# Performance work log

Measured on AMD Instinct MI355X. Metric: run time of the kernel, lower is better.

The kernel has to match this reference:

```python
import jax, jax.numpy as jnp
from jax import lax
import numpy as np

D_MODEL = 2048
BATCH = 4
SEQ = 2048
DEPTH = 2
DEC_BATCH = 32
DEC_SEQ = 4
PAST_LEN = 8192

H_A = 8
DK_A = 128
DV_A = 128
QK_A = H_A * DK_A
V_A = H_A * DV_A
CONV_K = 4
CONV_CH = 2 * QK_A + V_A
GDN_CHUNK = 64
DIL_GROUPS = ((128, 1), (512, 4), (2048, 16))
N_GROUPS = len(DIL_GROUPS)
H_G = 4
HD_B = 128
QKV_B = N_GROUPS * H_G * HD_B
OUT_B = H_G * HD_B
Q_BLOCK = 128
POOL_WINDOWS = (2, 4, 8, 16)
C_POOL = 1024
CG = C_POOL // len(POOL_WINDOWS)
POOL_HIST = max(POOL_WINDOWS) - 1
D_FF = ((8 * D_MODEL + 3 * 256 - 1) // (3 * 256)) * 256
EPS = 1e-6
L2_EPS = 1e-6
IN_SPLITS = (QK_A, QK_A, V_A, V_A, H_A, H_A, QKV_B, QKV_B, QKV_B, C_POOL, D_MODEL, D_MODEL, D_MODEL)
N_IN = sum(IN_SPLITS)


def _rms_norm(x, gain):
    xf = x.astype(jnp.float32)
    y = xf * lax.rsqrt(jnp.mean(xf * xf, axis=-1, keepdims=True) + EPS)
    return (y * gain.astype(jnp.float32)).astype(x.dtype)


def _split(x, sizes):
    cuts = [int(c) for c in np.cumsum(sizes)[:-1]]
    return jnp.split(x, cuts, axis=-1)


def _l2norm(x):
    return x * lax.rsqrt(jnp.sum(x * x, axis=-1, keepdims=True) + L2_EPS)


def _causal_conv(hist, u, w):
    T = u.shape[1]
    xp = jnp.concatenate([hist.astype(u.dtype), u], axis=1)
    out = xp[:, 0:T] * w[0]
    for j in range(1, CONV_K):
        out = out + xp[:, j:j + T] * w[j]
    return out, xp[:, -(CONV_K - 1):]


def _gdn_chunked(q, k, v, g, beta, s0, chunk):
    Bn, T, H, DK = q.shape
    DV = v.shape[-1]
    N = T // chunk

    def blocks(t):
        return t.reshape(Bn, N, chunk, H, t.shape[-1]).transpose(1, 0, 3, 2, 4)

    qc, kc, vc = blocks(q), blocks(k), blocks(v)
    gc = jnp.cumsum(g.reshape(Bn, N, chunk, H).transpose(1, 0, 3, 2), axis=-1)
    bc = beta.reshape(Bn, N, chunk, H).transpose(1, 0, 3, 2)
    incl = jnp.tril(jnp.ones((chunk, chunk), dtype=bool))
    strict = jnp.tril(jnp.ones((chunk, chunk), dtype=bool), k=-1)
    diff = gc[..., :, None] - gc[..., None, :]
    decay = jnp.where(incl, jnp.exp(jnp.where(incl, diff, 0.0)), 0.0)
    kb = kc * bc[..., None]
    lower = jnp.where(strict, jnp.einsum('nbhid,nbhjd->nbhij', kb, kc) * decay, 0.0)
    eye = jnp.eye(chunk, dtype=jnp.float32)
    tinv = lax.linalg.triangular_solve(eye + lower, jnp.broadcast_to(eye, lower.shape), left_side=True, lower=True)
    u = tinv @ (vc * bc[..., None])
    w = tinv @ (kb * jnp.exp(gc)[..., None])
    a_intra = jnp.where(incl, jnp.einsum('nbhid,nbhjd->nbhij', qc, kc) * decay, 0.0)

    def step(s, xs):
        qi, ki, ui, wi, gi, ai = xs
        v_new = ui - wi @ s
        o = (qi * jnp.exp(gi)[..., None]) @ s + ai @ v_new
        g_last = gi[..., -1]
        s = s * jnp.exp(g_last)[..., None, None] + jnp.einsum('bhcd,bhce->bhde', ki * jnp.exp(g_last[..., None] - gi)[..., None], v_new)
        return s, o

    s_final, o = lax.scan(step, s0, (qc, kc, u, w, gc, a_intra))
    o = o.transpose(1, 0, 3, 2, 4).reshape(Bn, T, H, DV)
    return o, s_final


def _dilated_group(q, k, v, q_idx, dil, n_back):
    dist = jnp.arange(n_back + 1) * dil
    idx = q_idx[:, None] - dist[None, :]
    valid = idx >= 0
    idx = jnp.maximum(idx, 0)
    kg = k[:, idx].astype(jnp.float32)
    vg = v[:, idx].astype(jnp.float32)
    s = jnp.einsum('bqhd,bqjhd->bqhj', q.astype(jnp.float32), kg) * (HD_B ** -0.5)
    s = jnp.where(valid[None, :, None, :], s, -jnp.inf)
    m = jnp.max(s, axis=-1)
    p = jnp.exp(s - m[..., None])
    return jnp.einsum('bqhj,bqjhd->bqhd', p, vg), m, jnp.sum(p, axis=-1)


def _dilated_mixture(qs, ks, vs, q_idxs):
    parts = [_dilated_group(q, k, v, qi, dil, win // dil)
             for q, k, v, qi, (win, dil) in zip(qs, ks, vs, q_idxs, DIL_GROUPS)]
    m_all = jnp.stack([pt[1] for pt in parts])
    e = jnp.exp(m_all - jnp.max(m_all, axis=0))
    num = sum(e[i][..., None] * parts[i][0] for i in range(N_GROUPS))
    den = sum(e[i] * parts[i][2] for i in range(N_GROUPS))
    return num / den[..., None]


def _dilated_prompt(q, k, v):
    Bn, S = q.shape[:2]
    nb = S // Q_BLOCK
    qb = q.reshape(Bn, nb, Q_BLOCK, N_GROUPS, H_G, HD_B).transpose(1, 0, 2, 3, 4, 5)
    k_g = [k[:, :, gi] for gi in range(N_GROUPS)]
    v_g = [v[:, :, gi] for gi in range(N_GROUPS)]

    def blk(args):
        i, qi = args
        q_idx = i * Q_BLOCK + jnp.arange(Q_BLOCK)
        return _dilated_mixture([qi[:, :, gi] for gi in range(N_GROUPS)], k_g, v_g, [q_idx] * N_GROUPS)

    o = lax.map(blk, (jnp.arange(nb), qb))
    return o.transpose(1, 0, 2, 3, 4).reshape(Bn, S, H_G, HD_B)


def _multiscale_pool(hist, u, pos):
    T = u.shape[1]
    xp = jnp.concatenate([hist.astype(u.dtype), u], axis=1)
    xf = xp.astype(jnp.float32)
    csum = jnp.concatenate([jnp.zeros_like(xf[:, :1]), jnp.cumsum(xf, axis=1)], axis=1)
    end = csum[:, POOL_HIST + 1:POOL_HIST + 1 + T]
    means = []
    for gi, win in enumerate(POOL_WINDOWS):
        ch = slice(gi * CG, (gi + 1) * CG)
        start = csum[:, POOL_HIST + 1 - win:POOL_HIST + 1 - win + T, ch]
        cnt = jnp.minimum(win, pos + 1).astype(jnp.float32)[None, :, None]
        means.append((end[..., ch] - start) / cnt)
    mixed = jnp.concatenate(means, axis=-1) - xf[:, POOL_HIST:]
    return mixed.astype(u.dtype), xp[:, -POOL_HIST:]


def _layer(x, lp, hist, prompt):
    (w_in, conv_w, a_log, dt_bias, gdn_gain, w_pool, pool_scale,
     w_br_a, w_br_b, w_br_c, w_out, w_gu, w_down,
     g_pre_mix, g_post_mix, g_pre_ffn, g_post_ffn) = lp
    conv_hist, s0, pool_hist, win_hists = hist
    Bn, T, _ = x.shape
    dt = x.dtype
    h = _rms_norm(x, g_pre_mix)
    (qa, ka, va, za, ba, aa, qb, kb, vb, uc, ga, gb, gc) = _split(h @ w_in, IN_SPLITS)

    qkv, conv_new = _causal_conv(conv_hist, jnp.concatenate([qa, ka, va], axis=-1), conv_w)
    qkv = jax.nn.silu(qkv).astype(jnp.float32)
    q, k, v = _split(qkv, (QK_A, QK_A, V_A))
    q = _l2norm(q.reshape(Bn, T, H_A, DK_A)) * (DK_A ** -0.5)
    k = _l2norm(k.reshape(Bn, T, H_A, DK_A))
    v = v.reshape(Bn, T, H_A, DV_A)
    beta = jax.nn.sigmoid(ba.astype(jnp.float32))
    g = -jnp.exp(a_log.astype(jnp.float32)) * jax.nn.softplus(aa.astype(jnp.float32) + dt_bias.astype(jnp.float32))
    chunk = GDN_CHUNK if prompt else T
    o, s_new = _gdn_chunked(q, k, v, g, beta, s0.astype(jnp.float32), chunk)
    o = o * lax.rsqrt(jnp.mean(o * o, axis=-1, keepdims=True) + EPS) * gdn_gain.astype(jnp.float32)
    o = o * jax.nn.silu(za.astype(jnp.float32).reshape(Bn, T, H_A, DV_A))
    out_a = o.reshape(Bn, T, V_A).astype(dt)

    qb = qb.reshape(Bn, T, N_GROUPS, H_G, HD_B)
    kb = kb.reshape(Bn, T, N_GROUPS, H_G, HD_B)
    vb = vb.reshape(Bn, T, N_GROUPS, H_G, HD_B)
    kv_new = [jnp.stack([kb[:, :, gi], vb[:, :, gi]], axis=2) for gi in range(N_GROUPS)]
    if prompt:
        ob = _dilated_prompt(qb, kb, vb)
        kv_all = kv_new
    else:
        kv_all = [jnp.concatenate([win_hists[gi].astype(dt), kv_new[gi]], axis=1) for gi in range(N_GROUPS)]
        q_idxs = [kv.shape[1] - T + jnp.arange(T) for kv in kv_all]
        ob = _dilated_mixture([qb[:, :, gi] for gi in range(N_GROUPS)],
                              [kv[:, :, 0] for kv in kv_all], [kv[:, :, 1] for kv in kv_all], q_idxs)
    win_new = [kv_all[gi][:, -win:] for gi, (win, _) in enumerate(DIL_GROUPS)]
    out_b = ob.reshape(Bn, T, OUT_B).astype(dt)

    pos = jnp.arange(T) + (0 if prompt else PAST_LEN)
    pooled, pool_new = _multiscale_pool(pool_hist, uc, pos)
    oc = jnp.einsum('btgc,gcd->btgd', pooled.reshape(Bn, T, len(POOL_WINDOWS), CG), w_pool).reshape(Bn, T, C_POOL) * pool_scale

    merged = (jax.nn.sigmoid(ga) * (out_a @ w_br_a)
              + jax.nn.sigmoid(gb) * (out_b @ w_br_b)
              + jax.nn.sigmoid(gc) * (oc @ w_br_c))
    x = x + _rms_norm(merged @ w_out, g_post_mix)

    gate, up = _split(_rms_norm(x, g_pre_ffn) @ w_gu, (D_FF, D_FF))
    x = x + _rms_norm((jax.nn.silu(gate) * up) @ w_down, g_post_ffn)
    return x, (win_new[0], win_new[1], win_new[2], s_new.astype(dt), conv_new, pool_new)


def setup_inputs(seed: int = 0) -> dict:
    key = jax.random.key(seed)
    ks = jax.random.split(key, 32)
    f32 = jnp.float32

    def nrm(k, shape, s=1.0):
        return jax.random.normal(k, shape, f32) * s

    wb = [min(win, PAST_LEN) for win, _ in DIL_GROUPS]
    return {
        'x_prompt': nrm(ks[0], (BATCH, SEQ, D_MODEL)),
        'x_sample': nrm(ks[1], (DEC_BATCH, DEC_SEQ, D_MODEL)),
        'cache_win1': nrm(ks[2], (DEPTH, DEC_BATCH, wb[0], 2, H_G, HD_B)),
        'cache_win2': nrm(ks[3], (DEPTH, DEC_BATCH, wb[1], 2, H_G, HD_B)),
        'cache_win3': nrm(ks[4], (DEPTH, DEC_BATCH, wb[2], 2, H_G, HD_B)),
        'state_gdn': nrm(ks[5], (DEPTH, DEC_BATCH, H_A, DK_A, DV_A), 0.1),
        'state_conv': nrm(ks[6], (DEPTH, DEC_BATCH, CONV_K - 1, CONV_CH)),
        'state_pool': nrm(ks[7], (DEPTH, DEC_BATCH, POOL_HIST, C_POOL)),
        'w_in': nrm(ks[8], (DEPTH, D_MODEL, N_IN), D_MODEL ** -0.5),
        'conv_w': nrm(ks[9], (DEPTH, CONV_K, CONV_CH), CONV_K ** -0.5),
        'a_log': jnp.log(jax.random.uniform(ks[10], (DEPTH, H_A), f32, 1.0, 16.0)),
        'dt_bias': jnp.log(jnp.expm1(jax.random.uniform(ks[11], (DEPTH, H_A), f32, 1e-3, 0.1))),
        'gdn_gain': 1.0 + nrm(ks[12], (DEPTH, DV_A), 0.02),
        'w_pool': nrm(ks[13], (DEPTH, len(POOL_WINDOWS), CG, CG), CG ** -0.5),
        'pool_scale': 1.0 + nrm(ks[14], (DEPTH, C_POOL), 0.02),
        'w_br_a': nrm(ks[15], (DEPTH, V_A, D_MODEL), V_A ** -0.5),
        'w_br_b': nrm(ks[16], (DEPTH, OUT_B, D_MODEL), OUT_B ** -0.5),
        'w_br_c': nrm(ks[17], (DEPTH, C_POOL, D_MODEL), C_POOL ** -0.5),
        'w_out': nrm(ks[18], (DEPTH, D_MODEL, D_MODEL), D_MODEL ** -0.5),
        'w_gu': nrm(ks[19], (DEPTH, D_MODEL, 2 * D_FF), D_MODEL ** -0.5),
        'w_down': nrm(ks[20], (DEPTH, D_FF, D_MODEL), D_FF ** -0.5),
        'g_pre_mix': 1.0 + nrm(ks[21], (DEPTH, D_MODEL), 0.02),
        'g_post_mix': 1.0 + nrm(ks[22], (DEPTH, D_MODEL), 0.02),
        'g_pre_ffn': 1.0 + nrm(ks[23], (DEPTH, D_MODEL), 0.02),
        'g_post_ffn': 1.0 + nrm(ks[24], (DEPTH, D_MODEL), 0.02),
    }


def reference(x_prompt, x_sample, cache_win1, cache_win2, cache_win3, state_gdn, state_conv, state_pool,
              w_in, conv_w, a_log, dt_bias, gdn_gain, w_pool, pool_scale, w_br_a, w_br_b, w_br_c,
              w_out, w_gu, w_down, g_pre_mix, g_post_mix, g_pre_ffn, g_post_ffn):
# ... rest of the reference not shown
```

## Files before the change

### kernel.hip

```cpp
#include <hip/hip_runtime.h>
#include <cstdio>
#include <cstdint>

#ifndef MK_ONE_LAUNCH
#define MK_ONE_LAUNCH 1
#endif

#define GAS __attribute__((address_space(1)))
#define CAS __attribute__((address_space(4)))
typedef const float* cfp_t;
#define LAS __attribute__((address_space(3)))
typedef unsigned short bf16;
typedef unsigned v4u __attribute__((ext_vector_type(4)));
typedef unsigned v2u __attribute__((ext_vector_type(2)));
typedef float f32x4 __attribute__((ext_vector_type(4)));
typedef float f32x2 __attribute__((ext_vector_type(2)));
typedef short bf16x8 __attribute__((ext_vector_type(8)));

constexpr int D = 2048, BATCH = 4, SEQ = 2048, DEPTH = 2, DB = 32, DS = 4;
constexpr int MP = BATCH * SEQ;
constexpr int MS = DB * DS;
constexpr int MV = MP + MS;
constexpr int MT = 8448;
constexpr int HA = 8, CONVCH = 3072;
// ... 191 lines not shown
__device__ __forceinline__ unsigned xb_add(unsigned* p, unsigned v) { return __hip_atomic_fetch_add(p, v, __ATOMIC_RELAXED, __HIP_MEMORY_SCOPE_AGENT); }
__device__ __forceinline__ unsigned xb_xcc_id() { return (unsigned)__builtin_amdgcn_s_getreg((3 << 11) | 20) & 0xFu; }
#define XB_SPIN(cond, bar) do { unsigned _sp = 0; while (cond) { __builtin_amdgcn_s_sleep(1); \
    if ((++_sp & 255u) == 0u) { if (xb_ld(&(bar)[XB_TMO])) break; if (_sp > XB_SPIN_CAP) { atomicAdd(&(bar)[XB_TMO], 1u); break; } } } } while (0)
struct XcdBarrier { unsigned* bar; unsigned x; volatile LAS unsigned* st; };
__device__ __forceinline__ XcdBarrier xcd_barrier_post(unsigned* bar, volatile LAS unsigned* st) {
    XcdBarrier b; b.bar = bar; b.x = xb_xcc_id(); b.st = st;
    if (threadIdx.x == 0) (void)xb_add(&bar[XB_XCNT(b.x)], 1u);
    return b;
}
__device__ __forceinline__ void xcd_barrier_complete(unsigned* bar, unsigned x, unsigned& nloc, unsigned& nx) {
    const unsigned G = gridDim.x * gridDim.y * gridDim.z;
    unsigned sum, cnt, mine, sp = 0u;
    for (;;) {
        sum = 0u; cnt = 0u; mine = 0u;
#pragma unroll
        for (unsigned j = 0; j < 16; ++j) { const unsigned c = xb_ld(&bar[XB_XCNT(j)]); sum += c; cnt += (c > 0u) ? 1u : 0u; mine = (j == x) ? c : mine; }
        if (sum == G) break;
        __builtin_amdgcn_s_sleep(1);
        if ((++sp & 255u) == 0u) { if (xb_ld(&bar[XB_TMO])) break; if (sp > XB_SPIN_CAP) { atomicAdd(&bar[XB_TMO], 1u); break; } }
    }
    nloc = mine > 0u ? mine : 1u; nx = cnt > 0u ? cnt : 1u;
}
__device__ __forceinline__ void xcd_barrier(const XcdBarrier& b) {
    asm volatile("s_waitcnt vmcnt(0)" ::: "memory");
    __syncthreads();
    if (threadIdx.x == 0) {
        unsigned* bar = b.bar;
        __builtin_amdgcn_s_waitcnt(0);
        unsigned nloc = b.st[0], nx = b.st[1];
        if (nloc == 0u) { xcd_barrier_complete(bar, b.x, nloc, nx); b.st[0] = nloc; b.st[1] = nx; }
        const unsigned old = xb_add(&bar[XB_XSUB(b.x)], 1u);
        const unsigned gen = old / nloc;
        if (old + 1u == (gen + 1u) * nloc) {
            __builtin_amdgcn_fence(__ATOMIC_RELEASE, "agent");
            asm volatile("s_waitcnt vmcnt(0)" ::: "memory");
            const unsigned og = xb_add(&bar[XB_TOP], 1u);
            const unsigned tg = og / nx;
            if (og + 1u == (tg + 1u) * nx) xb_add(&bar[XB_TOPGEN], 1u);
            else XB_SPIN(xb_ld(&bar[XB_TOPGEN]) == tg, bar);
            __builtin_amdgcn_fence(__ATOMIC_ACQUIRE, "agent");
            xb_add(&bar[XB_XGEN(b.x)], 1u);
            asm volatile("s_waitcnt vmcnt(0)" ::: "memory");
        } else {
            XB_SPIN(xb_ld(&bar[XB_XGEN(b.x)]) == gen, bar);
            __builtin_amdgcn_fence(__ATOMIC_ACQUIRE, "agent");
            asm volatile("s_waitcnt vmcnt(0)" ::: "memory");
        }
    }
    __syncthreads();
}

constexpr int NWAVES = 8;
constexpr int RING_BYTES = 131072, LDSCTL_OFF = RING_BYTES, MISC_OFF = LDSCTL_OFF + 320, LDS_BYTES = 147456;
constexpr int CW_BAR = 4096;

struct Args { const float* in[25]; float* out; unsigned char* ws; int ph_lo, ph_hi; };
struct Frame {
    LAS unsigned char* lds;
    int tid, lane, wave, vcu, G;
    const CAS cfp_t* in; float* out; unsigned char* ws;
};

__device__ __forceinline__ int launder(int x) { asm volatile("" : "+v"(x)); return x; }
template <class T> __device__ __forceinline__ T* launder_p(T* p) { asm volatile("" : "+s"(p)); return p; }
__device__ __forceinline__ const CAS cfp_t* launder_k(const CAS cfp_t* p) { asm volatile("" : "+s"(p)); return p; }
#define RELANE(F0) Frame F = F0; F.lane = launder(F0.lane); F.tid = launder(F0.tid)

struct EpiStore {
    bf16* O; int ldc; int sig_pn;
    __device__ __forceinline__ void operator()(const f32x4 (&acc)[2][2][4][2], const pg8::Unit& u, int wr, int wc, int fr, int fq) const {
        const int row0 = u.pm * 256 + wr * 64 + fr, col0 = u.pn * 256 + wc * 32 + 8 * fq; const bool sg = u.pn >= sig_pn;
#pragma unroll
        for (int ai = 0; ai < 2; ++ai)
#pragma unroll
            for (int m = 0; m < 4; ++m) { bf16* rowp = O + (size_t)(row0 + ai * 128 + m * 16) * ldc + col0;
#pragma unroll
                for (int bj = 0; bj < 2; ++bj) { f32x4 v0 = acc[ai][bj][m][0], v1 = acc[ai][bj][m][1];
                    if (sg) {
#pragma unroll
                        for (int j = 0; j < 4; ++j) { v0[j] = sigm(v0[j]); v1[j] = sigm(v1[j]); } }
                    v4u w; w.x = pg8::cvt_pk_bf16(v0[0], v0[1]); w.y = pg8::cvt_pk_bf16(v0[2], v0[3]); w.z = pg8::cvt_pk_bf16(v1[0], v1[1]); w.w = pg8::cvt_pk_bf16(v1[2], v1[3]);
                    *(v4u*)(rowp + bj * 128) = w; } }
    }
};
template <bool ACCUM> struct EpiMerge {
    bf16* O; const bf16* gate;
    __device__ __forceinline__ void operator()(const f32x4 (&acc)[2][2][4][2], const pg8::Unit& u, int wr, int wc, int fr, int fq) const {
        const int row0 = u.pm * 256 + wr * 64 + fr, col0 = u.pn * 256 + wc * 32 + 8 * fq;
#pragma unroll
        for (int ai = 0; ai < 2; ++ai)
#pragma unroll
            for (int m = 0; m < 4; ++m) { const int row = row0 + ai * 128 + m * 16; bf16* rowp = O + (size_t)row * D + col0; const bf16* gp = gate + (size_t)row * NIN + col0;
#pragma unroll
                for (int bj = 0; bj < 2; ++bj) {
                    float gv[8]; unpack8(*(const v4u*)(gp + bj * 128), gv);
                    float o[8];
#pragma unroll
                    for (int j = 0; j < 4; ++j) { o[j] = acc[ai][bj][m][0][j] * gv[j]; o[4 + j] = acc[ai][bj][m][1][j] * gv[4 + j]; }
                    if (ACCUM) { float p[8]; unpack8(*(const v4u*)(rowp + bj * 128), p);
#pragma unroll
                        for (int j = 0; j < 8; ++j) o[j] += p[j]; }
                    v4u w; w.x = pg8::cvt_pk_bf16(o[0], o[1]); w.y = pg8::cvt_pk_bf16(o[2], o[3]); w.z = pg8::cvt_pk_bf16(o[4], o[5]); w.w = pg8::cvt_pk_bf16(o[6], o[7]);
                    *(v4u*)(rowp + bj * 128) = w; }
                asm volatile("" ::: "memory"); }
    }
};
// ... 184 lines not shown
#pragma unroll
                for (int j = 0; j < 2; ++j) { const int c0 = 512 * j + 8 * lane; float xv[8]; unpack8(*(const v4u*)(prow + PC_UC + c0), xv);
                    *(f32x4*)(dst + c0) = (f32x4){xv[0], xv[1], xv[2], xv[3]}; *(f32x4*)(dst + c0 + 4) = (f32x4){xv[4], xv[5], xv[6], xv[7]}; } }
            if (samp && t == 0) {
                float* dst = out + O_SPOOL + (size_t)(l * DB + b) * PHIST * CPOOL; const float* src = phist + 4 * CPOOL;
                for (int i = lane; i < 11 * CPOOL / 4; i += 64) *(f32x4*)(dst + 4 * i) = *(const f32x4*)(src + 4 * i);
            }
#pragma unroll
            for (int gi = 0; gi < 3; ++gi) {
                const int win = 128 << (2 * gi); const int w = samp ? win - DS + t : t - (SEQ - win);
                if (w >= 0) {
                    const size_t obase = samp ? (gi == 0 ? O_SW1 : gi == 1 ? O_SW2 : O_SW3) : (gi == 0 ? O_PW1 : gi == 1 ? O_PW2 : O_PW3);
                    float* dst = out + obase + ((size_t)(l * (samp ? DB : BATCH) + b) * win + w) * 1024;
#pragma unroll
                    for (int kv = 0; kv < 2; ++kv) { float xv[8]; unpack8(*(const v4u*)(prow + (kv ? PC_VB : PC_KB) + gi * 512 + 8 * lane), xv);
                        *(f32x4*)(dst + kv * 512 + 8 * lane) = (f32x4){xv[0], xv[1], xv[2], xv[3]}; *(f32x4*)(dst + kv * 512 + 8 * lane + 4) = (f32x4){xv[4], xv[5], xv[6], xv[7]}; }
                }
            }
        }
    }
}

__device__ __forceinline__ void gdn_scan_item(Frame& F0, int row0, int T, int h, int s, const float* S0, float* Sout) {
    RELANE(F0);
    const int lane = F.lane, dvl = lane & 3, kg = lane >> 2;
    const bf16* QN = (const bf16*)(F.ws + WS_QN); const bf16* KN = (const bf16*)(F.ws + WS_KN); const bf16* VV = (const bf16*)(F.ws + WS_VV);
    const f32x4* TOK = (const f32x4*)(F.ws + WS_TOK); float* ORAW = (float*)(F.ws + WS_ORAW);
    float S[8];
#pragma unroll
    for (int i = 0; i < 8; ++i) S[i] = S0 ? S0[(size_t)(8 * kg + i) * 128 + 4 * s + dvl] : 0.f;
#pragma unroll 2
    for (int t = 0; t < T; ++t) {
        const size_t r = (size_t)(row0 + t);
        float kf[8], qf[8]; unpack8(*(const v4u*)(KN + r * 1024 + h * 128 + 8 * kg), kf); unpack8(*(const v4u*)(QN + r * 1024 + h * 128 + 8 * kg), qf);
        const float v = bf1(VV[r * 1024 + h * 128 + 4 * s + dvl]);
        const f32x4 tk = TOK[r * 8 + h];
        float rk = 0.f, rq = 0.f;
#pragma unroll
        for (int i = 0; i < 8; ++i) { rk += kf[i] * S[i]; rq += qf[i] * S[i]; }
        rk += __shfl_xor(rk, 4); rq += __shfl_xor(rq, 4); rk += __shfl_xor(rk, 8); rq += __shfl_xor(rq, 8);
        rk += __shfl_xor(rk, 16); rq += __shfl_xor(rq, 16); rk += __shfl_xor(rk, 32); rq += __shfl_xor(rq, 32);
        const float a = tk.x, d = tk.y * (v - a * rk), o = a * rq + tk.z * d;
#pragma unroll
        for (int i = 0; i < 8; ++i) S[i] = a * S[i] + kf[i] * d;
        if (kg == 0) ORAW[r * 1024 + h * 128 + 4 * s + dvl] = o;
    }
#pragma unroll
    for (int i = 0; i < 8; ++i) Sout[(size_t)(8 * kg + i) * 128 + 4 * s + dvl] = S[i];
}


template <int CTRL> __device__ __forceinline__ float dpp_f(float x) { return __builtin_bit_cast(float, __builtin_amdgcn_update_dpp(0, __builtin_bit_cast(int, x), CTRL, 0xf, 0xf, true)); }
__device__ __forceinline__ float row16_sum(float x) { x += dpp_f<0xB1>(x); x += dpp_f<0x4E>(x); x += dpp_f<0x124>(x); x += dpp_f<0x128>(x); return x; }
constexpr int SCAN_WAVE_LDS = 2 * 8192 + 512 + 512;
__device__ __forceinline__ void gdn_scan_prompt(Frame& F0, int l, int item) {
    RELANE(F0);
    const int lane = F.lane, kg = lane & 15, dvl = lane >> 4;
    const int s = item & 31, bh = item >> 5, b = bh >> 3, h = bh & 7, row0 = SEQ * b;
    LAS unsigned char* base = F.lds + F.wave * SCAN_WAVE_LDS;
    const bf16* QN = (const bf16*)(F.ws + WS_QN); const bf16* KN = (const bf16*)(F.ws + WS_KN); const bf16* VV = (const bf16*)(F.ws + WS_VV);
    const f32x4* TOK = (const f32x4*)(F.ws + WS_TOK); float* ORAW = (float*)(F.ws + WS_ORAW);
    const bf16* kqsrc = ((lane & 31) < 16 ? KN : QN) + (size_t)(row0 + (lane >> 5)) * 1024 + h * 128 + 8 * (lane & 15);
    const f32x4* toksrc = TOK + (size_t)(row0 + (lane & 15)) * 8 + h;
    const bf16* vsrc = VV + (size_t)(row0 + (lane & 15)) * 1024 + h * 128 + 4 * s;
    float S[8];
#pragma unroll
    for (int i = 0; i < 8; ++i) S[i] = 0.f;
    v4u R[8]; f32x4 Rt = (f32x4){0.f, 0.f, 0.f, 0.f}; v2u Rv = (v2u){0u, 0u};
#define SCAN_LOAD(blk) do { _Pragma("unroll") for (int i = 0; i < 8; ++i) R[i] = *(const v4u*)(kqsrc + (size_t)((blk) * 16 + 2 * i) * 1024); \
        if (lane < 16) { Rt = toksrc[(size_t)(blk) * 16 * 8]; Rv = *(const v2u*)(vsrc + (size_t)(blk) * 16 * 1024); } } while (0)
#define SCAN_WRITE(bufsel) do { _Pragma("unroll") for (int i = 0; i < 8; ++i) *(LAS v4u*)(base + (bufsel) * 8192 + (lane + 64 * i) * 16) = R[i]; \
        if (lane < 16) { *(LAS f32x4*)(base + 16384 + (bufsel) * 256 + lane * 16) = Rt; *(LAS f32x4*)(base + 16896 + (bufsel) * 256 + lane * 16) = (f32x4){bf_lo(Rv.x), bf_hi(Rv.x), bf_lo(Rv.y), bf_hi(Rv.y)}; } } while (0)
    SCAN_LOAD(0); SCAN_WRITE(0);
    constexpr int NBLK = SEQ / 16;
#pragma unroll 1
    for (int blk = 0; blk < NBLK; ++blk) {
        const int cur = blk & 1;
        if (blk + 1 < NBLK) SCAN_LOAD(blk + 1);
        const LAS unsigned char* kb = base + cur * 8192 + kg * 16; const LAS unsigned char* tb = base + 16384 + cur * 256; const LAS unsigned char* vb = base + 16896 + cur * 256 + dvl * 4;
        float osel = 0.f;
#pragma unroll
        for (int j = 0; j < 16; ++j) {
            float kf[8], qf[8]; unpack8(*(const LAS v4u*)(kb + j * 512), kf); unpack8(*(const LAS v4u*)(kb + j * 512 + 256), qf);
            const f32x4 tk = *(const LAS f32x4*)(tb + j * 16); const float v = *(const LAS float*)(vb + j * 16);
            float rk = 0.f, rq = 0.f;
#pragma unroll
            for (int i = 0; i < 8; ++i) { rk += kf[i] * S[i]; rq += qf[i] * S[i]; }
            rk = row16_sum(rk); rq = row16_sum(rq);
            const float a = tk.x, d = tk.y * (v - a * rk), o = a * rq + tk.z * d;
#pragma unroll
            for (int i = 0; i < 8; ++i) S[i] = a * S[i] + kf[i] * d;
            osel = (kg == j) ? o : osel;
        }
        ORAW[(size_t)(row0 + blk * 16 + kg) * 1024 + h * 128 + 4 * s + dvl] = osel;
        if (blk + 1 < NBLK) SCAN_WRITE(cur ^ 1);
    }
#undef SCAN_LOAD
#undef SCAN_WRITE
    float* Sout = F.out + O_PGDN + (size_t)((l * BATCH + b) * HA + h) * 16384;
#pragma unroll
    for (int i = 0; i < 8; ++i) Sout[(size_t)(8 * kg + i) * 128 + 4 * s + dvl] = S[i];
}

constexpr int VT_PITCH = 144, VT_WAVE_LDS = 64 * VT_PITCH, VT_ITEMS = BATCH * 3 * 4 * 2 * 32;
__device__ __forceinline__ void vt_item(Frame& F0, int item) {
    RELANE(F0);
    const int lane = F.lane; LAS unsigned char* T = F.lds + F.wave * VT_WAVE_LDS;
    const int ch = item & 31, dh = (item >> 5) & 1, hh = (item >> 6) & 3, bg = item >> 8, g = bg % 3, b = bg / 3;
    const int dil = 1 << (2 * g), Lc = SEQ >> (2 * g), pos0 = ch * 64, rho = pos0 / Lc, i0 = pos0 % Lc;
    const bf16* PROJ = (const bf16*)(F.ws + WS_PROJ); bf16* VT = (bf16*)(F.ws + WS_VT);
    const bf16* src = PROJ + ((size_t)b * SEQ + (size_t)(i0 + lane) * dil + rho) * NIN + PC_VB + g * 512 + hh * 128 + 64 * dh;
    v4u x[8];
#pragma unroll
    for (int c = 0; c < 8; ++c) x[c] = *(const v4u*)(src + 8 * c);
#pragma unroll
    for (int c = 0; c < 8; ++c) { const unsigned w[4] = {x[c].x, x[c].y, x[c].z, x[c].w};
#pragma unroll
        for (int e = 0; e < 4; ++e) { *(LAS unsigned short*)(T + (8 * c + 2 * e) * VT_PITCH + 2 * lane) = (unsigned short)(w[e] & 0xffffu); *(LAS unsigned short*)(T + (8 * c + 2 * e + 1) * VT_PITCH + 2 * lane) = (unsigned short)(w[e] >> 16); } }
    asm volatile("s_waitcnt lgkmcnt(0)" ::: "memory");
    bf16* dst = VT + ((size_t)((b * 3 + g) * 4 + hh) * 128 + 64 * dh) * 2048 + pos0;
#pragma unroll
    for (int it = 0; it < 8; ++it) { const int p = lane + 64 * it, row = p >> 3, cc = p & 7; const v4u v = *(const LAS v4u*)(T + row * VT_PITCH + 16 * cc); *(v4u*)(dst + (size_t)row * 2048 + 8 * cc) = v; }
    asm volatile("s_waitcnt lgkmcnt(0)" ::: "memory");
}

typedef float f32x16 __attribute__((ext_vector_type(16)));
constexpr int ATT_UNITS = BATCH * 4 * 192;
__device__ __forceinline__ void attn_unit(Frame& F0, int unit) {
    RELANE(F0);
    const int lane = F.lane, r = lane & 31, h = lane >> 5;
    const int bh = unit / 192, b = bh >> 2, hh = bh & 3, u = unit % 192, g = u >> 6, v = u & 63;
    const int dil = 1 << (2 * g), ntpc = 64 >> (2 * g), rho = v / ntpc, i0 = (v % ntpc) * 32, Lc = SEQ >> (2 * g);
    const bf16* PROJ = (const bf16*)(F.ws + WS_PROJ);
    const bf16* cbase = PROJ + ((size_t)b * SEQ + rho) * NIN + g * 512 + hh * 128 + 8 * h;
    const bf16* qp = cbase + (size_t)(i0 + r) * dil * NIN + PC_QB;
    bf16x8 qf[8];
#pragma unroll
    for (int ks = 0; ks < 8; ++ks) qf[ks] = *(const bf16x8*)(qp + 16 * ks);
    f32x16 st[5]; float mx = -1e30f;
#pragma unroll
    for (int kt = 0; kt < 5; ++kt) {
        const int k0 = i0 - 128 + 32 * kt;
#pragma unroll
        for (int i = 0; i < 16; ++i) st[kt][i] = -1e30f;
        if (k0 >= 0) {
            const bf16* kp = cbase + (size_t)(k0 + r) * dil * NIN + PC_KB;
            f32x16 acc;
#pragma unroll
            for (int i = 0; i < 16; ++i) acc[i] = 0.f;
#pragma unroll
            for (int ks = 0; ks < 8; ++ks) acc = __builtin_amdgcn_mfma_f32_32x32x16_bf16(*(const bf16x8*)(kp + 16 * ks), qf[ks], acc, 0, 0, 0);
#pragma unroll
            for (int i = 0; i < 16; ++i) { const int row = (i & 3) + 8 * (i >> 2) + 4 * h; float sv = acc[i];
                if (kt == 0 && row < r) sv = -1e30f;
// ... 95 lines not shown
        }
    }
    const float inv = 1.f / ls;
#pragma unroll
    for (int e = 0; e < 8; ++e) o[e] *= inv;
    *(v4u*)((bf16*)(F.ws + WS_OBG) + ((size_t)part * MV + row) * 512 + 8 * lane) = pack8(o);
    if (l16 == 0) *(f32x2*)((float*)(F.ws + WS_AST) + (((size_t)part * MV + row) * 4 + (lane >> 4)) * 2) = (f32x2){mx, ls};
}

__device__ __forceinline__ void gdn_gate_rows(Frame& F0, int l) {
    RELANE(F0);
    const int lane = F.lane, gw = F.vcu * NWAVES + F.wave, NGW = F.G * NWAVES;
    const float* ORAW = (const float*)(F.ws + WS_ORAW); const bf16* PROJ = (const bf16*)(F.ws + WS_PROJ); bf16* OUTA = (bf16*)(F.ws + WS_OUTA);
    const float* gain = F.in[12] + (size_t)l * 128;
    for (int r = gw; r < MV; r += NGW) {
#pragma unroll
        for (int j = 0; j < 4; ++j) {
            const int c0 = 256 * j + 4 * lane; const f32x4 o = *(const f32x4*)(ORAW + (size_t)r * 1024 + c0);
            float ss = (o.x * o.x + o.y * o.y) + (o.z * o.z + o.w * o.w);
            ss += __shfl_xor(ss, 1); ss += __shfl_xor(ss, 2); ss += __shfl_xor(ss, 4); ss += __shfl_xor(ss, 8); ss += __shfl_xor(ss, 16);
            const float rstd = rsqrtf(ss * (1.f / 128.f) + EPS);
            const f32x4 g = *(const f32x4*)(gain + (c0 & 127)); const v2u zu = *(const v2u*)(PROJ + (size_t)r * NIN + PC_ZA + c0);
            const float z0 = bf_lo(zu.x), z1 = bf_hi(zu.x), z2 = bf_lo(zu.y), z3 = bf_hi(zu.y);
            v2u w; w.x = pk2(o.x * rstd * g.x * silu(z0), o.y * rstd * g.y * silu(z1)); w.y = pk2(o.z * rstd * g.z * silu(z2), o.w * rstd * g.w * silu(z3));
            *(v2u*)(OUTA + (size_t)r * 1024 + c0) = w;
        }
        {
            const int c0 = 8 * lane, hh = lane >> 4; const float* ast = (const float*)(F.ws + WS_AST); const bf16* obg = (const bf16*)(F.ws + WS_OBG);
            const int np = r < MP ? 3 : 6;
            f32x2 sg[6]; float M = -1e30f;
#pragma unroll
            for (int g = 0; g < 6; ++g) { sg[g] = (f32x2){-1e30f, 0.f}; if (g < np) sg[g] = *(const f32x2*)(ast + (((size_t)g * MV + r) * 4 + hh) * 2); M = fmaxf(M, sg[g].x); }
            float wg[6], den = 0.f;
#pragma unroll
            for (int g = 0; g < 6; ++g) { wg[g] = __builtin_amdgcn_exp2f(sg[g].x - M) * sg[g].y; den += wg[g]; }
            const float inv = 1.f / den; float o[8];
#pragma unroll
            for (int e = 0; e < 8; ++e) o[e] = 0.f;
#pragma unroll
            for (int g = 0; g < 6; ++g) if (g < np) { float x[8]; unpack8(*(const v4u*)(obg + ((size_t)g * MV + r) * 512 + c0), x); const float w = wg[g] * inv;
#pragma unroll
                for (int e = 0; e < 8; ++e) o[e] += w * x[e]; }
            *(v4u*)((bf16*)(F.ws + WS_OUTB) + (size_t)r * 512 + c0) = pack8(o);
        }
    }
}


constexpr int CP_PER_B = 31 + 127 + 511, CP_NSUB = DB * CP_PER_B;
__device__ __forceinline__ void side_queue(Frame& F0, int l, volatile LAS unsigned* qctr) {
    RELANE(F0);
    const int lane = F.lane;
    const int cper = (CP_NSUB + F.G - 1) / F.G, c0 = (int)blockIdx.x * cper, ncp = max(0, min(CP_NSUB, c0 + cper) - c0);
    const int wper = (l + 1 < DEPTH) ? (IT_LAYER + F.G - 1) / F.G : 0, w0 = (int)blockIdx.x * wper, nw = max(0, min(IT_LAYER, w0 + wper) - w0);
    LAS float* scr = (LAS float*)(F.lds + (F.wave < 4 ? F.wave * SCAN_WAVE_LDS : 4 * SCAN_WAVE_LDS + (F.wave - 4) * 8448));
    for (;;) {
        unsigned q = 0; if (lane == 0) q = __hip_atomic_fetch_add((LAS unsigned*)qctr, 1u, __ATOMIC_RELAXED, __HIP_MEMORY_SCOPE_WORKGROUP);
        q = (unsigned)__builtin_amdgcn_readfirstlane((int)q);
        if ((int)q >= ncp + nw) break;
        if ((int)q < ncp) {
            const int c = c0 + (int)q, b = c / CP_PER_B, rc = c % CP_PER_B; const int gi = rc < 31 ? 0 : rc < 158 ? 1 : 2, k = rc - (gi == 0 ? 0 : gi == 1 ? 31 : 158), win = 128 << (2 * gi);
            const f32x4* src = (const f32x4*)(F.in[2 + gi] + ((size_t)(l * DB + b) * win + DS + 4 * k) * 1024) + lane;
            f32x4* dst = (f32x4*)(F.out + (gi == 0 ? O_SW1 : gi == 1 ? O_SW2 : O_SW3) + ((size_t)(l * DB + b) * win + 4 * k) * 1024) + lane;
            f32x4 v[16];
#pragma unroll
            for (int i = 0; i < 16; ++i) v[i] = __builtin_nontemporal_load(src + 64 * i);
#pragma unroll
            for (int i = 0; i < 16; ++i) __builtin_nontemporal_store(v[i], dst + 64 * i);
        } else weight_item(F, l + 1, w0 + (int)q - ncp, scr);
    }
}


__device__ __forceinline__ f32x16 skinny_kloop(const bf16* ap, const bf16* bp, int nks, f32x16 acc) {
#pragma unroll 4
    for (int ks = 0; ks < nks; ++ks) acc = __builtin_amdgcn_mfma_f32_32x32x16_bf16(*(const bf16x8*)(ap + 16 * ks), *(const bf16x8*)(bp + 16 * ks), acc, 0, 0, 0);
    return acc;
}
__device__ __forceinline__ f32x2 skinny_reduce(Frame& F, const f32x16& acc) {
    LAS float* P = (LAS float*)F.lds; const int r = F.lane & 31, h = F.lane >> 5;
    __syncthreads();
#pragma unroll
    for (int i = 0; i < 16; ++i) P[(F.wave * 32 + (i & 3) + 8 * (i >> 2) + 4 * h) * 33 + r] = acc[i];
    __syncthreads();
    const int row = F.tid >> 4, col = 2 * (F.tid & 15); f32x2 o = {0.f, 0.f};
#pragma unroll
    for (int w = 0; w < 8; ++w) { o.x += P[(w * 32 + row) * 33 + col]; o.y += P[(w * 32 + row) * 33 + col + 1]; }
    return o;
}
__device__ __forceinline__ void skinny_store(Frame& F0, const bf16* A, int lda, const bf16* Bt, int K, bf16* O) {
    RELANE(F0);
    const int r = F.lane & 31, h = F.lane >> 5, kw = K / 8;
    for (int unit = blockIdx.x; unit < 256; unit += F.G) {
        const int mt = unit >> 6, nt = unit & 63;
        f32x16 acc;
#pragma unroll
        for (int i = 0; i < 16; ++i) acc[i] = 0.f;
        acc = skinny_kloop(A + (size_t)(MP + 32 * mt + r) * lda + F.wave * kw + 8 * h, Bt + (size_t)(32 * nt + r) * K + F.wave * kw + 8 * h, kw / 16, acc);
        const f32x2 o = skinny_reduce(F, acc);
        *(unsigned*)(O + (size_t)(MP + 32 * mt + (F.tid >> 4)) * D + 32 * nt + 2 * (F.tid & 15)) = pk2(o.x, o.y);
    }
}
__device__ __forceinline__ void skinny_merge(Frame& F0, const unsigned char* wl) {
    RELANE(F0);
    const int r = F.lane & 31, h = F.lane >> 5; const bf16* PROJ = (const bf16*)(F.ws + WS_PROJ);
    for (int unit = blockIdx.x; unit < 256; unit += F.G) {
        const int mt = unit >> 6, nt = unit & 63;
        f32x16 tot;
// ... 5 lines not shown
            const bf16* A = (const bf16*)(F.ws + (br == 0 ? WS_OUTA : br == 1 ? WS_OUTB : WS_OC)); const bf16* Bt = (const bf16*)(wl + (br == 0 ? WO_BRA : br == 1 ? WO_BRB : WO_BRC));
            f32x16 acc;
#pragma unroll
            for (int i = 0; i < 16; ++i) acc[i] = 0.f;
            acc = skinny_kloop(A + (size_t)(MP + 32 * mt + r) * K + F.wave * kw + 8 * h, Bt + (size_t)(32 * nt + r) * K + F.wave * kw + 8 * h, kw / 16, acc);
            const bf16* gp = PROJ + (size_t)(MP + 32 * mt + 4 * h) * NIN + PC_GATE + br * 2048 + 32 * nt + r;
#pragma unroll
            for (int i = 0; i < 16; ++i) tot[i] += acc[i] * bf1(gp[(size_t)((i & 3) + 8 * (i >> 2)) * NIN]);
        }
        const f32x2 o = skinny_reduce(F, tot);
        *(unsigned*)((bf16*)(F.ws + WS_MERGED) + (size_t)(MP + 32 * mt + (F.tid >> 4)) * D + 32 * nt + 2 * (F.tid & 15)) = pk2(o.x, o.y);
    }
}

constexpr int N_PHASES = 1 + 10 * DEPTH;
__global__ void __launch_bounds__(NWAVES * 64, 2) fwd(Args args) {
    extern __shared__ __attribute__((aligned(16))) unsigned char lds_raw[];
    Frame F;
    F.lds = (LAS unsigned char*)lds_raw;
    F.tid = threadIdx.x; F.lane = F.tid & 63; F.wave = __builtin_amdgcn_readfirstlane(F.tid >> 6);
    F.G = gridDim.x; { const int bx = blockIdx.x; F.vcu = (F.G % 8 == 0) ? (bx % 8) * (F.G / 8) + bx / 8 : bx; }
    const CAS Args* const ap = (const CAS Args*)__builtin_amdgcn_kernarg_segment_ptr();
    F.in = ap->in; F.out = args.out; F.ws = args.ws;
    volatile LAS unsigned* MISC = (volatile LAS unsigned*)(F.lds + MISC_OFF);
    for (int u = F.tid; u < (LDS_BYTES - LDSCTL_OFF) / 4; u += NWAVES * 64) ((LAS unsigned*)(F.lds + LDSCTL_OFF))[u] = 0u;
    __syncthreads();
#if MK_ONE_LAUNCH
    XcdBarrier bar = xcd_barrier_post((unsigned*)(F.ws + WS_CTL) + CW_BAR, MISC + 8);
#define GRID_BAR() xcd_barrier(bar)
#else
#define GRID_BAR() do {} while (0)
#endif
    const int lo = args.ph_lo, hi = args.ph_hi;
#ifndef PHMASK
#define PHMASK 0x7ff
#endif
#define IN(k) (lo <= (k) && (k) < hi)
#define EN(j) ((PHMASK >> (j)) & 1)
#ifndef REPMASK
#define REPMASK 0
#endif
#ifndef SUBREP
#define SUBREP 0
#endif
#define SUBR(j) for (int sr_ = 0; sr_ < 1 + ((SUBREP >> (j)) & 1); ++sr_)
#define REPEAT(j) for (int rep_ = 0; rep_ < 1 + ((REPMASK >> (j)) & 1); ++rep_)
#define REPBAR() do { if (rep_) GRID_BAR(); F.ws = launder_p(args.ws); F.out = launder_p(args.out); F.in = launder_k(ap->in); } while (0)
#define SEAM(k) do { if (IN(k) && IN((k) + 1)) GRID_BAR(); } while (0)
    const int gw = F.vcu * NWAVES + F.wave, NGW = F.G * NWAVES;
    bf16* const H = (bf16*)(F.ws + WS_H); bf16* const PROJ = (bf16*)(F.ws + WS_PROJ);

    if (EN(0) && IN(0)) REPEAT(0) { REPBAR();
        LAS float* scr = (LAS float*)(F.lds + F.wave * 16384);
        for (int it = gw; it < IT_LAYER; it += NGW) weight_item(F, 0, it, scr);
        __syncthreads();
        stage_wba(F, 0);
        thin_rows(F, F.in[0], F.in[1], nullptr, nullptr, nullptr, F.in[21], true, 0);
        __syncthreads();
    }
    SEAM(0);
#pragma unroll 1
    for (int l = 0; l < DEPTH; ++l) {
        const int pb = 1 + 10 * l;
        unsigned char* wl = F.ws + WS_W + (size_t)l * WL_BYTES;
        if (EN(1) && IN(pb + 0)) REPEAT(1) { REPBAR();
            pg8::Gemm g{H, (const bf16*)(wl + WO_IN), D, D, D, 0}; pg8::StaticOrder S; S.init(MT, NIN, F.G, (int)blockIdx.x);
            EpiStore E{PROJ, NIN, PC_GATE / 256};
            pg8::gemm_phase<EpiStore, pg8::StaticOrder>(F.lds, g, S, E);
        }
        SEAM(pb + 0);
        if (EN(2) && IN(pb + 1)) REPEAT(2) { REPBAR(); prep_rows(F, l); for (int it = gw; it < VT_ITEMS; it += NGW) vt_item(F, it); }
        SEAM(pb + 1);
        if (EN(3) && IN(pb + 2)) REPEAT(3) { REPBAR();
            if (F.tid == 0) MISC[16] = 0u;
            { pg8::Gemm g{(const bf16*)(F.ws + WS_POOLED), (const bf16*)(wl + WO_POOL), 1024, 256, 256, 512}; pg8::StaticOrder S; S.init(MT, 1024, F.G, (int)blockIdx.x);
              EpiStore E{(bf16*)(F.ws + WS_OC), 1024, 1 << 30};
              pg8::gemm_phase<EpiStore, pg8::StaticOrder>(F.lds, g, S, E); }
            SUBR(3) for (int it = gw; it < DB * HA * 32; it += NGW) { const int s = it & 31, bh = it >> 5, b = bh >> 3, h = bh & 7;
                gdn_scan_item(F, MP + DS * b, DS, h, s, F.in[5] + (size_t)((l * DB + b) * HA + h) * 16384, F.out + O_SGDN + (size_t)((l * DB + b) * HA + h) * 16384); }
            if (F.wave < 4) {
                SUBR(0) for (int it = F.vcu * 4 + F.wave; it < BATCH * HA * 32; it += F.G * 4) gdn_scan_prompt(F, l, it);
            } else {
                SUBR(1) for (int it = F.vcu * 4 + (F.wave - 4); it < ATT_UNITS; it += F.G * 4) attn_unit(F, it);
                SUBR(2) for (int it = F.vcu * 4 + (F.wave - 4); it < MS * 6; it += F.G * 4) attn_sample_item(F, l, it);
            }
            side_queue(F, l, MISC + 16);
        }
        SEAM(pb + 2);
        if (EN(4) && IN(pb + 3)) REPEAT(4) { REPBAR(); gdn_gate_rows(F, l); }
        SEAM(pb + 3);
        if (EN(5) && IN(pb + 4)) REPEAT(5) { REPBAR();
            pg8::StaticOrder S; S.init(MP, D, F.G, (int)blockIdx.x); bf16* MG = (bf16*)(F.ws + WS_MERGED);
            { pg8::Gemm g{(const bf16*)(F.ws + WS_OUTA), (const bf16*)(wl + WO_BRA), 1024, 1024, 1024, 0}; EpiMerge<false> E{MG, PROJ + PC_GATE}; pg8::gemm_phase<EpiMerge<false>, pg8::StaticOrder>(F.lds, g, S, E); }
            { pg8::Gemm g{(const bf16*)(F.ws + WS_OUTB), (const bf16*)(wl + WO_BRB), 512, 512, 512, 0}; EpiMerge<true> E{MG, PROJ + PC_GATE + 2048}; pg8::gemm_phase<EpiMerge<true>, pg8::StaticOrder>(F.lds, g, S, E); }
            { pg8::Gemm g{(const bf16*)(F.ws + WS_OC), (const bf16*)(wl + WO_BRC), 1024, 1024, 1024, 0}; EpiMerge<true> E{MG, PROJ + PC_GATE + 4096}; pg8::gemm_phase<EpiMerge<true>, pg8::StaticOrder>(F.lds, g, S, E); }
            skinny_merge(F, wl);
        }
        SEAM(pb + 4);
        if (EN(6) && IN(pb + 5)) REPEAT(6) { REPBAR();
            pg8::Gemm g{(const bf16*)(F.ws + WS_MERGED), (const bf16*)(wl + WO_OUT), D, D, D, 0}; pg8::StaticOrder S; S.init(MP, D, F.G, (int)blockIdx.x);
            EpiStore E{(bf16*)(F.ws + WS_Y), D, 1 << 30};
            pg8::gemm_phase<EpiStore, pg8::StaticOrder>(F.lds, g, S, E);
            skinny_store(F, (const bf16*)(F.ws + WS_MERGED), D, (const bf16*)(wl + WO_OUT), D, (bf16*)(F.ws + WS_Y));
        }
        SEAM(pb + 5);
        if (EN(7) && IN(pb + 6)) REPEAT(7) { REPBAR();
            const float* xa = l == 0 ? F.in[0] : (const float*)(F.ws + WS_X2); const float* xb = l == 0 ? F.in[1] : (const float*)(F.ws + WS_X2) + (size_t)MP * D;
// ... 52 lines not shown
```

Before: 4.199 ms.

## Stage GDN scan operands as fp32 in LDS, software-pipeline loads, hoist layer-1 weight prep

```diff
diff --git a/kernel.hip b/kernel.hip
--- a/kernel.hip
+++ b/kernel.hip
@@ -267,7 +267,7 @@
 }
 
 constexpr int NWAVES = 8;
-constexpr int RING_BYTES = 131072, LDSCTL_OFF = RING_BYTES, MISC_OFF = LDSCTL_OFF + 320, LDS_BYTES = 147456;
+constexpr int RING_BYTES = 131072, SCANTV_BYTES = 8192, LDSCTL_OFF = RING_BYTES + SCANTV_BYTES, MISC_OFF = LDSCTL_OFF + 320, LDS_BYTES = 147456;
 constexpr int CW_BAR = 4096;
 
 struct Args { const float* in[25]; float* out; unsigned char* ws; int ph_lo, ph_hi; };
@@ -558,46 +558,58 @@
 
 template <int CTRL> __device__ __forceinline__ float dpp_f(float x) { return __builtin_bit_cast(float, __builtin_amdgcn_update_dpp(0, __builtin_bit_cast(int, x), CTRL, 0xf, 0xf, true)); }
 __device__ __forceinline__ float row16_sum(float x) { x += dpp_f<0xB1>(x); x += dpp_f<0x4E>(x); x += dpp_f<0x124>(x); x += dpp_f<0x128>(x); return x; }
-constexpr int SCAN_WAVE_LDS = 2 * 8192 + 512 + 512;
+constexpr int SCAN_BUF = 16 * 1024, SCAN_WAVE_LDS = 2 * SCAN_BUF;
+constexpr int SCAN_TV_OFF = 4 * SCAN_WAVE_LDS;
 __device__ __forceinline__ void gdn_scan_prompt(Frame& F0, int l, int item) {
     RELANE(F0);
     const int lane = F.lane, kg = lane & 15, dvl = lane >> 4;
     const int s = item & 31, bh = item >> 5, b = bh >> 3, h = bh & 7, row0 = SEQ * b;
-    LAS unsigned char* base = F.lds + F.wave * SCAN_WAVE_LDS;
+    LAS unsigned char* base = F.lds + F.wave * SCAN_WAVE_LDS; LAS unsigned char* tvb = F.lds + SCAN_TV_OFF + F.wave * 2048;
     const bf16* QN = (const bf16*)(F.ws + WS_QN); const bf16* KN = (const bf16*)(F.ws + WS_KN); const bf16* VV = (const bf16*)(F.ws + WS_VV);
     const f32x4* TOK = (const f32x4*)(F.ws + WS_TOK); float* ORAW = (float*)(F.ws + WS_ORAW);
     const bf16* kqsrc = ((lane & 31) < 16 ? KN : QN) + (size_t)(row0 + (lane >> 5)) * 1024 + h * 128 + 8 * (lane & 15);
     const f32x4* toksrc = TOK + (size_t)(row0 + (lane & 15)) * 8 + h;
     const bf16* vsrc = VV + (size_t)(row0 + (lane & 15)) * 1024 + h * 128 + 4 * s;
-    float S[8];
-#pragma unroll
-    for (int i = 0; i < 8; ++i) S[i] = 0.f;
+    f32x2 S[4];
+#pragma unroll
+    for (int i = 0; i < 4; ++i) S[i] = (f32x2){0.f, 0.f};
     v4u R[8]; f32x4 Rt = (f32x4){0.f, 0.f, 0.f, 0.f}; v2u Rv = (v2u){0u, 0u};
 #define SCAN_LOAD(blk) do { _Pragma("unroll") for (int i = 0; i < 8; ++i) R[i] = *(const v4u*)(kqsrc + (size_t)((blk) * 16 + 2 * i) * 1024); \
         if (lane < 16) { Rt = toksrc[(size_t)(blk) * 16 * 8]; Rv = *(const v2u*)(vsrc + (size_t)(blk) * 16 * 1024); } } while (0)
-#define SCAN_WRITE(bufsel) do { _Pragma("unroll") for (int i = 0; i < 8; ++i) *(LAS v4u*)(base + (bufsel) * 8192 + (lane + 64 * i) * 16) = R[i]; \
-        if (lane < 16) { *(LAS f32x4*)(base + 16384 + (bufsel) * 256 + lane * 16) = Rt; *(LAS f32x4*)(base + 16896 + (bufsel) * 256 + lane * 16) = (f32x4){bf_lo(Rv.x), bf_hi(Rv.x), bf_lo(Rv.y), bf_hi(Rv.y)}; } } while (0)
+#define SCAN_WRITE(bufsel) do { _Pragma("unroll") for (int i = 0; i < 8; ++i) { LAS f32x4* d = (LAS f32x4*)(base + (bufsel) * SCAN_BUF + (lane + 64 * i) * 32); \
+            d[0] = (f32x4){bf_lo(R[i].x), bf_hi(R[i].x), bf_lo(R[i].y), bf_hi(R[i].y)}; d[1] = (f32x4){bf_lo(R[i].z), bf_hi(R[i].z), bf_lo(R[i].w), bf_hi(R[i].w)}; } \
+        if (lane < 16) { LAS f32x4* t4 = (LAS f32x4*)(tvb + (bufsel) * 1024 + lane * 64); t4[0] = (f32x4){Rt.x, Rt.y, Rt.z, bf_lo(Rv.x)}; t4[1] = (f32x4){Rt.x, Rt.y, Rt.z, bf_hi(Rv.x)}; t4[2] = (f32x4){Rt.x, Rt.y, Rt.z, bf_lo(Rv.y)}; t4[3] = (f32x4){Rt.x, Rt.y, Rt.z, bf_hi(Rv.y)}; } } while (0)
     SCAN_LOAD(0); SCAN_WRITE(0);
     constexpr int NBLK = SEQ / 16;
 #pragma unroll 1
     for (int blk = 0; blk < NBLK; ++blk) {
         const int cur = blk & 1;
         if (blk + 1 < NBLK) SCAN_LOAD(blk + 1);
-        const LAS unsigned char* kb = base + cur * 8192 + kg * 16; const LAS unsigned char* tb = base + 16384 + cur * 256; const LAS unsigned char* vb = base + 16896 + cur * 256 + dvl * 4;
+        const LAS unsigned char* kb = base + cur * SCAN_BUF + kg * 32; const LAS unsigned char* tb = tvb + cur * 1024 + dvl * 16;
         float osel = 0.f;
+        f32x4 rk0[3], rk1[3], rq0[3], rq1[3], rtk[3];
+#define SCAN_LD(j, sl) do { rk0[sl] = *(const LAS f32x4*)(kb + (j) * 1024); rk1[sl] = *(const LAS f32x4*)(kb + (j) * 1024 + 16); rq0[sl] = *(const LAS f32x4*)(kb + (j) * 1024 + 512); rq1[sl] = *(const LAS f32x4*)(kb + (j) * 1024 + 528); \
+            rtk[sl] = *(const LAS f32x4*)(tb + (j) * 64); } while (0)
+        SCAN_LD(0, 0); SCAN_LD(1, 1);
 #pragma unroll
         for (int j = 0; j < 16; ++j) {
-            float kf[8], qf[8]; unpack8(*(const LAS v4u*)(kb + j * 512), kf); unpack8(*(const LAS v4u*)(kb + j * 512 + 256), qf);
-            const f32x4 tk = *(const LAS f32x4*)(tb + j * 16); const float v = *(const LAS float*)(vb + j * 16);
-            float rk = 0.f, rq = 0.f;
-#pragma unroll
-            for (int i = 0; i < 8; ++i) { rk += kf[i] * S[i]; rq += qf[i] * S[i]; }
-            rk = row16_sum(rk); rq = row16_sum(rq);
+            const int sl = j % 3;
+            if (j + 2 < 16) SCAN_LD(j + 2, (j + 2) % 3);
+            const f32x4 k0 = rk0[sl], k1 = rk1[sl], q0 = rq0[sl], q1 = rq1[sl];
+            const f32x2 kf[4] = {(f32x2){k0.x, k0.y}, (f32x2){k0.z, k0.w}, (f32x2){k1.x, k1.y}, (f32x2){k1.z, k1.w}}, qf[4] = {(f32x2){q0.x, q0.y}, (f32x2){q0.z, q0.w}, (f32x2){q1.x, q1.y}, (f32x2){q1.z, q1.w}};
+            const f32x4 tk = rtk[sl]; const float v = tk.w;
+            f32x2 rk2 = kf[0] * S[0], rq2 = qf[0] * S[0];
+#pragma unroll
+            for (int i = 1; i < 4; ++i) { rk2 = __builtin_elementwise_fma(kf[i], S[i], rk2); rq2 = __builtin_elementwise_fma(qf[i], S[i], rq2); }
+            const float rk = row16_sum(rk2.x + rk2.y), rq = row16_sum(rq2.x + rq2.y);
             const float a = tk.x, d = tk.y * (v - a * rk), o = a * rq + tk.z * d;
-#pragma unroll
-            for (int i = 0; i < 8; ++i) S[i] = a * S[i] + kf[i] * d;
+            const f32x2 a2 = {a, a}, d2 = {d, d};
+#pragma unroll
+            for (int i = 0; i < 4; ++i) S[i] = __builtin_elementwise_fma(kf[i], d2, a2 * S[i]);
             osel = (kg == j) ? o : osel;
-        }
+            __builtin_amdgcn_sched_barrier(0);
+        }
+#undef SCAN_LD
         ORAW[(size_t)(row0 + blk * 16 + kg) * 1024 + h * 128 + 4 * s + dvl] = osel;
         if (blk + 1 < NBLK) SCAN_WRITE(cur ^ 1);
     }
@@ -605,7 +617,7 @@
 #undef SCAN_WRITE
     float* Sout = F.out + O_PGDN + (size_t)((l * BATCH + b) * HA + h) * 16384;
 #pragma unroll
-    for (int i = 0; i < 8; ++i) Sout[(size_t)(8 * kg + i) * 128 + 4 * s + dvl] = S[i];
+    for (int i = 0; i < 4; ++i) { Sout[(size_t)(8 * kg + 2 * i) * 128 + 4 * s + dvl] = S[i].x; Sout[(size_t)(8 * kg + 2 * i + 1) * 128 + 4 * s + dvl] = S[i].y; }
 }
 
 constexpr int VT_PITCH = 144, VT_WAVE_LDS = 64 * VT_PITCH, VT_ITEMS = BATCH * 3 * 4 * 2 * 32;
@@ -807,8 +819,8 @@
     RELANE(F0);
     const int lane = F.lane;
     const int cper = (CP_NSUB + F.G - 1) / F.G, c0 = (int)blockIdx.x * cper, ncp = max(0, min(CP_NSUB, c0 + cper) - c0);
-    const int wper = (l + 1 < DEPTH) ? (IT_LAYER + F.G - 1) / F.G : 0, w0 = (int)blockIdx.x * wper, nw = max(0, min(IT_LAYER, w0 + wper) - w0);
-    LAS float* scr = (LAS float*)(F.lds + (F.wave < 4 ? F.wave * SCAN_WAVE_LDS : 4 * SCAN_WAVE_LDS + (F.wave - 4) * 8448));
+    const int wper = 0,     w0 = (int)blockIdx.x * wper, nw = max(0, min(IT_LAYER, w0 + wper) - w0);
+    LAS float* scr = (LAS float*)F.lds;
     for (;;) {
         unsigned q = 0; if (lane == 0) q = __hip_atomic_fetch_add((LAS unsigned*)qctr, 1u, __ATOMIC_RELAXED, __HIP_MEMORY_SCOPE_WORKGROUP);
         q = (unsigned)__builtin_amdgcn_readfirstlane((int)q);
@@ -920,7 +932,7 @@
 
     if (EN(0) && IN(0)) REPEAT(0) { REPBAR();
         LAS float* scr = (LAS float*)(F.lds + F.wave * 16384);
-        for (int it = gw; it < IT_LAYER; it += NGW) weight_item(F, 0, it, scr);
+        for (int it = gw; it < 2 * IT_LAYER; it += NGW) { const int l = it >= IT_LAYER ? 1 : 0; weight_item(F, l, it - l * IT_LAYER, scr); }
         __syncthreads();
         stage_wba(F, 0);
         thin_rows(F, F.in[0], F.in[1], nullptr, nullptr, nullptr, F.in[21], true, 0);
```

Measured after the change: 4.060 ms. 3.3% less time.
